# Optimization experiments

Hardware: AMD Instinct MI355X
Metric: run time of the kernel (lower is better)

Reference implementation:

```python
import math
import jax
import jax.numpy as jnp
from jax import lax

D_MODEL = 1024
BATCH = 4
SEQ = 4096
DEPTH = 4
DEC_BATCH = 128
DEC_SEQ = 8
PAST_LEN = 8192

F32 = jnp.float32
N_EVEN = (DEPTH + 1) // 2
N_ODD = DEPTH // 2
PLE_DIM = 256
NORM_EPS = 1e-6
MASK_NEG = -1e30
F_FLOOR = 1e-30
DEEPNORM_ALPHA = (2 * DEPTH) ** 0.25
DEEPNORM_BETA = (8 * DEPTH) ** -0.25

A_HEADS = 4
A_DK = 128
A_DV = 128
A_CONV = 4
A_CHUNK = 64
A_QK = A_HEADS * A_DK
A_VW = A_HEADS * A_DV
A_CONV_CH = 2 * A_QK + A_VW

B_HEADS = 8
B_KV_HEADS = 2
B_HD = 64
B_GROUP = B_HEADS // B_KV_HEADS
B_QW = B_HEADS * B_HD
B_KVW = B_KV_HEADS * B_HD
WINDOW = 128
ROT_DIM = B_HD // 4
ROPE_THETA = 500000.0

OFF_A_GATE = A_CONV_CH
OFF_A_DECAY = OFF_A_GATE + A_VW
OFF_A_BETA = OFF_A_DECAY + A_HEADS
OFF_B_Q = OFF_A_BETA + A_HEADS
OFF_B_K = OFF_B_Q + B_QW
OFF_B_V = OFF_B_K + B_KVW
OFF_B_GATE = OFF_B_V + B_KVW
EVEN_IN = OFF_B_GATE + B_QW
EVEN_SPLITS = (OFF_A_GATE, OFF_A_DECAY, OFF_A_BETA, OFF_B_Q, OFF_B_K, OFF_B_V, OFF_B_GATE)

C_HEADS = 8
C_DK = D_MODEL // C_HEADS
C_DV = D_MODEL // C_HEADS
C_CHUNK = 32
ODD_IN = 4 * D_MODEL


def layer_norm(x, g, b):
    xf = x.astype(F32)
    mu = jnp.mean(xf, -1, keepdims=True)
    xc = xf - mu
    var = jnp.mean(xc * xc, -1, keepdims=True)
    return (xc * lax.rsqrt(var + NORM_EPS) * g.astype(F32) + b.astype(F32)).astype(x.dtype)


def rms_norm(x, g):
    xf = x.astype(F32)
    return (xf * lax.rsqrt(jnp.mean(xf * xf, -1, keepdims=True) + NORM_EPS) * g.astype(F32)).astype(x.dtype)


def l2_normalize(t):
    tf = t.astype(F32)
    return (tf * lax.rsqrt(jnp.sum(tf * tf, -1, keepdims=True) + NORM_EPS)).astype(t.dtype)


def masked_exp(mask, d):
    return jnp.where(mask, jnp.exp(jnp.where(mask, d, 0.0)), 0.0)


def causal_conv(x, buf, w):
    l = x.shape[1]
    xp = jnp.concatenate([buf.astype(x.dtype), x], axis=1)
    y = sum(xp[:, j:j + l] * w[j] for j in range(A_CONV))
    return jax.nn.silu(y), xp[:, xp.shape[1] - (A_CONV - 1):]


def rotary(x, pos):
    inv = ROPE_THETA ** (-jnp.arange(0, ROT_DIM, 2, dtype=F32) / ROT_DIM)
    ang = pos.astype(F32)[:, None] * inv[None, :]
    cos = jnp.cos(ang)[None, :, None, :]
    sin = jnp.sin(ang)[None, :, None, :]
    xf = x.astype(F32)
    x1 = xf[..., :ROT_DIM // 2]
    x2 = xf[..., ROT_DIM // 2:ROT_DIM]
    rot = jnp.concatenate([x1 * cos - x2 * sin, x2 * cos + x1 * sin], -1).astype(x.dtype)
    return jnp.concatenate([rot, x[..., ROT_DIM:]], -1)


def pad_chunks(t, c, nc, l):
    t = jnp.pad(t, [(0, 0), (0, nc * c - l)] + [(0, 0)] * (t.ndim - 2))
    t = t.reshape((t.shape[0], nc, c) + t.shape[2:])
    return jnp.moveaxis(t, 3, 1)


def unchunk(o, l):
    nc, n, h, c, dv = o.shape
    return o.transpose(1, 0, 3, 2, 4).reshape(n, nc * c, h, dv)[:, :l]


def gated_delta_rule(q, k, v, g, beta, s0):
    n, l, h, dk = q.shape
    out_dtype = v.dtype
    c = min(A_CHUNK, l)
    nc = -(-l // c)
    q, k, v, g, beta = (pad_chunks(t.astype(F32), c, nc, l) for t in (q, k, v, g, beta))
    q = q * dk ** -0.5
    G = jnp.cumsum(g, axis=-1)
    idx = jnp.arange(c)
    causal = idx[:, None] >= idx[None, :]
    strict = idx[:, None] > idx[None, :]
    decay = masked_exp(causal, G[..., :, None] - G[..., None, :])
    kb = k * beta[..., None]
    a_mat = jnp.where(strict, jnp.einsum('nhcid,nhcjd->nhcij', kb, k) * decay, 0.0)
    eye = jnp.eye(c, dtype=F32)
    t_inv = lax.linalg.triangular_solve(a_mat + eye, jnp.broadcast_to(eye, a_mat.shape), left_side=True, lower=True)
    eG = jnp.exp(G)
    u = jnp.einsum('nhcij,nhcje->nhcie', t_inv, v * beta[..., None])
    w = jnp.einsum('nhcij,nhcjd->nhcid', t_inv, kb * eG[..., None])
    qk = jnp.einsum('nhcid,nhcjd->nhcij', q, k) * decay
    q_dec = q * eG[..., None]
    k_dec = k * jnp.exp(G[..., -1:] - G)[..., None]
    g_last = eG[..., -1]

    def step(s, xs):
        qk_c, q_c, k_c, u_c, w_c, gl = xs
        v_new = u_c - jnp.einsum('nhid,nhde->nhie', w_c, s)
        o = jnp.einsum('nhid,nhde->nhie', q_c, s) + jnp.einsum('nhij,nhje->nhie', qk_c, v_new)
        s = s * gl[..., None, None] + jnp.einsum('nhid,nhie->nhde', k_c, v_new)
        return s, o

    xs = tuple(jnp.moveaxis(t, 2, 0) for t in (qk, q_dec, k_dec, u, w, g_last))
    s, o = lax.scan(step, s0.astype(F32), xs)
    return unchunk(o, l).astype(out_dtype), s.astype(s0.dtype)


def hgrn2_recurrence(q, k, v, logf, s0):
    n, l, h, dk = q.shape
    out_dtype = v.dtype
    c = min(C_CHUNK, l)
    nc = -(-l // c)
    q, k, v, logf = (pad_chunks(t.astype(F32), c, nc, l) for t in (q, k, v, logf))
    q = q * dk ** -0.5
    G = jnp.cumsum(logf, axis=-2)
    idx = jnp.arange(c)
    causal = (idx[:, None] >= idx[None, :])[..., None]

    def step(s, xs):
        q_c, k_c, v_c, G_c = xs
        dec = masked_exp(causal, G_c[:, :, :, None, :] - G_c[:, :, None, :, :])
        a = jnp.einsum('nhid,nhijd,nhjd->nhij', q_c, dec, k_c)
        o = jnp.einsum('nhid,nhde->nhie', q_c * jnp.exp(G_c), s) + jnp.einsum('nhij,nhje->nhie', a, v_c)
        gl = G_c[:, :, -1]
        s = s * jnp.exp(gl)[..., None] + jnp.einsum('nhid,nhie->nhde', k_c * jnp.exp(gl[:, :, None] - G_c), v_c)
        return s, o

    xs = tuple(jnp.moveaxis(t, 2, 0) for t in (q, k, v, G))
    s, o = lax.scan(step, s0.astype(F32), xs)
    return unchunk(o, l).astype(out_dtype), s.astype(s0.dtype)


def sink_attention(q, k, v, mask, sinks):
    s = jnp.einsum('...qhgd,...khd->...hgqk', q, k).astype(F32) * B_HD ** -0.5
    s = jnp.where(mask, s, MASK_NEG)
    sink = sinks.astype(F32).reshape(B_KV_HEADS, B_GROUP, 1, 1)
    m = jnp.maximum(jnp.max(s, -1, keepdims=True), sink)
    p = jnp.where(mask, jnp.exp(s - m), 0.0)
    probs = p / (jnp.sum(p, -1, keepdims=True) + jnp.exp(sink - m))
    return jnp.einsum('...hgqk,...khd->...qhgd', probs.astype(v.dtype), v)


def swa_prompt(q, k, v, sinks):
    n, l = q.shape[:2]
    nb = l // WINDOW
    qb = q.reshape(n, nb, WINDOW, B_KV_HEADS, B_GROUP, B_HD)
    kb = k.reshape(n, nb, WINDOW, B_KV_HEADS, B_HD)
    vb = v.reshape(n, nb, WINDOW, B_KV_HEADS, B_HD)
    shift = lambda t: jnp.concatenate([jnp.zeros_like(t[:, :1]), t[:, :-1]], axis=1)
    kx = jnp.concatenate([shift(kb), kb], axis=2)
    vx = jnp.concatenate([shift(vb), vb], axis=2)
    qi = jnp.arange(WINDOW)[:, None] + WINDOW
    kj = jnp.arange(2 * WINDOW)[None, :]
    rel = qi - kj
    band = (rel >= 0) & (rel <= WINDOW)
    valid = (jnp.arange(nb)[:, None, None] > 0) | (kj >= WINDOW)[None]
    mask = (band[None] & valid)[:, None, None]
    return sink_attention(qb, kx, vx, mask, sinks).reshape(n, l, B_QW)


def swa_sample(q, k, v, k_buf, v_buf, sinks):
    n, l = q.shape[:2]
    kx = jnp.concatenate([k_buf.astype(k.dtype), k], axis=1)
    vx = jnp.concatenate([v_buf.astype(v.dtype), v], axis=1)
    qi = jnp.arange(l)[:, None] + WINDOW
    kj = jnp.arange(WINDOW + l)[None, :]
    rel = qi - kj
    mask = (rel >= 0) & (rel <= WINDOW)
    o = sink_attention(q.reshape(n, l, B_KV_HEADS, B_GROUP, B_HD), kx, vx, mask, sinks)
    return o.reshape(n, l, B_QW), kx[:, l:], vx[:, l:]


def even_mixer(x, pos, conv_buf, s0, win_k, win_v, w_in, conv_w, a_log, dt_bias, norm_g, sinks, w_out):
    n, l, _ = x.shape
    qkv_a, gate_a, a_in, b_in, q_b, k_b, v_b, gate_b = jnp.split(x @ w_in, EVEN_SPLITS, axis=-1)
    qkv_a, new_conv = causal_conv(qkv_a, conv_buf, conv_w)
    q_a, k_a, v_a = jnp.split(qkv_a, (A_QK, 2 * A_QK), axis=-1)
    q_a = l2_normalize(q_a.reshape(n, l, A_HEADS, A_DK))
    k_a = l2_normalize(k_a.reshape(n, l, A_HEADS, A_DK))
    v_a = v_a.reshape(n, l, A_HEADS, A_DV)
    log_decay = -jnp.exp(a_log.astype(F32)) * jax.nn.softplus(a_in.astype(F32) + dt_bias.astype(F32))
    beta = jax.nn.sigmoid(b_in.astype(F32))
    o_a, new_s = gated_delta_rule(q_a, k_a, v_a, log_decay, beta, s0)
    o_a = rms_norm(o_a, norm_g).reshape(n, l, A_VW) * jax.nn.silu(gate_a)
    q_b = rotary(q_b.reshape(n, l, B_HEADS, B_HD), pos)
    k_b = rotary(k_b.reshape(n, l, B_KV_HEADS, B_HD), pos)
    v_b = v_b.reshape(n, l, B_KV_HEADS, B_HD)
    if win_k is None:
        o_b = swa_prompt(q_b, k_b, v_b, sinks)
        new_k, new_v = k_b[:, l - WINDOW:], v_b[:, l - WINDOW:]
    else:
        o_b, new_k, new_v = swa_sample(q_b, k_b, v_b, win_k, win_v, sinks)
    o_b = o_b * jax.nn.silu(gate_b)
    y = jnp.concatenate([o_a, o_b], axis=-1) @ w_out
    return y, new_conv, new_s, new_k, new_v


def odd_mixer(x, s0, lb, w_in, norm_g, w_out):
    n, l, _ = x.shape
    q, f, i, gate = jnp.split(x @ w_in, 4, axis=-1)
    q = jax.nn.silu(q).reshape(n, l, C_HEADS, C_DK)
    zf = f.astype(F32)
    fg = lb + (1.0 - lb) * jax.nn.sigmoid(zf)
    logf = jnp.log(jnp.maximum(fg, F_FLOOR)).reshape(n, l, C_HEADS, C_DK)
    k = ((1.0 - lb) * jax.nn.sigmoid(-zf)).reshape(n, l, C_HEADS, C_DK)
    v = i.reshape(n, l, C_HEADS, C_DV)
    o, new_s = hgrn2_recurrence(q, k, v, logf, s0)
    o = rms_norm(o, norm_g).reshape(n, l, D_MODEL) * jax.nn.silu(gate)
    return o @ w_out, new_s


def post_layer(x, y, p, g, b, w_ple_proj, w_ple_gate):
    h = layer_norm(DEEPNORM_ALPHA * x + y, g, b)
# ... rest of the reference not shown
```

## Files before the change

kernel.hip:

```cpp
#include <hip/hip_runtime.h>
#include <hip/hip_cooperative_groups.h>
#include <cstdio>
namespace cg = cooperative_groups;
#include <stdint.h>
#include <math.h>

typedef unsigned short bf16_t;
typedef __attribute__((ext_vector_type(8))) short bf16x8;
typedef __attribute__((ext_vector_type(4))) float f32x4;

constexpr int D = 1024;
constexpr int NB = 4, SEQ = 4096, NS = 128, LS = 8;
constexpr int TP = NB * SEQ;
constexpr int TS = NS * LS;
constexpr int T = TP + TS;
constexpr int PLE = 256;
constexpr int EVEN_IN = 3336, EVEN_LD = 3456, ODD_LD = 4096;
constexpr int CONV_CH = 1536;
constexpr int C_QKV = 0, C_GA = 1536, C_QB = 2048, C_KB = 2560, C_VB = 2688, C_GB = 2816, C_AB = 3328;
constexpr float ALPHA = 1.681792830507429f;
constexpr float EPS = 1e-6f;

typedef __bf16 hw_bf16x2 __attribute__((ext_vector_type(2)));
typedef float hw_f32x2 __attribute__((ext_vector_type(2)));
__device__ __forceinline__ bf16_t f2bf(float f) { return __builtin_bit_cast(unsigned short, (__bf16)f); }
__device__ __forceinline__ unsigned pack_bf16(float lo, float hi) { const hw_f32x2 v = {lo, hi}; return __builtin_bit_cast(unsigned, __builtin_convertvector(v, hw_bf16x2)); }
__device__ __forceinline__ float4 unpack4(uint2 v) {
    float4 r; r.x = __uint_as_float(v.x << 16); r.y = __uint_as_float(v.x & 0xffff0000u); r.z = __uint_as_float(v.y << 16); r.w = __uint_as_float(v.y & 0xffff0000u); return r;
}
__device__ __forceinline__ void unpack8(const uint4 v, float (&f)[8]) {
    f[0] = __uint_as_float(v.x << 16); f[1] = __uint_as_float(v.x & 0xffff0000u); f[2] = __uint_as_float(v.y << 16); f[3] = __uint_as_float(v.y & 0xffff0000u);
    f[4] = __uint_as_float(v.z << 16); f[5] = __uint_as_float(v.z & 0xffff0000u); f[6] = __uint_as_float(v.w << 16); f[7] = __uint_as_float(v.w & 0xffff0000u);
}
__device__ __forceinline__ float bf2f(bf16_t h) { return __uint_as_float(((unsigned)h) << 16); }
__device__ __forceinline__ float sigmoidf_(float x) { return 1.0f / (1.0f + __expf(-x)); }
__device__ __forceinline__ float siluf_(float x) { return x / (1.0f + __expf(-x)); }
__device__ __forceinline__ float softplusf_(float x) { return fmaxf(x, 0.0f) + log1pf(__expf(-fabsf(x))); }

__shared__ __attribute__((aligned(16))) char g_smem[73728];

__device__ __forceinline__ int tid_opaque() { int t = threadIdx.x; asm volatile("" : "+v"(t)); return t; }

#define MEMFENCE() asm volatile("" ::: "memory")
#define LAUNDER(ptr) asm volatile("" : "+v"(ptr))

#define LAS __attribute__((address_space(3)))
__device__ __forceinline__ unsigned lds_base_addr() { return (unsigned)(size_t)(LAS char*)g_smem; }
__device__ __forceinline__ void glds16_asm(const void* gsrc, unsigned lds_dst) {
    unsigned keep;
    asm volatile("s_mov_b32 %0, m0\n\ts_mov_b32 m0, %2\n\ts_nop 0\n\tglobal_load_lds_dwordx4 %1, off\n\ts_mov_b32 m0, %0" : "=&s"(keep) : "v"(gsrc), "s"(lds_dst) : "memory");
}

struct Params {
    const float* x_prompt; const float* x_sample; const float* state_conv; const float* state_delta;
    const float* cache_k; const float* cache_v; const float* state_hgrn; const float* p_prompt; const float* p_sample;
    const float* w_in_even; const float* conv_w; const float* a_log; const float* dt_bias; const float* norm_a; const float* sinks;
    const float* w_out_even; const float* w_in_odd; const float* lb_raw; const float* norm_c; const float* w_out_odd;
    const float* ln_g; const float* ln_b; const float* w_ple_proj; const float* w_ple_gate;
    float* y_prompt; float* y_sample; float* conv_p; float* conv_s; float* delta_p; float* delta_s;
    float* wk_p; float* wk_s; float* wv_p; float* wv_s; float* hg_p; float* hg_s;
    bf16_t* wt_in_even; bf16_t* wt_out_even; bf16_t* wt_in_odd; bf16_t* wt_out_odd; bf16_t* wt_gate; bf16_t* wt_proj;
    bf16_t* p2; bf16_t* xb; bf16_t* qb; bf16_t* pb; bf16_t* proj; float* aux; float* rope;
    bf16_t* dnqkv; float* dngb; float* dno; bf16_t* qr; float* kr; bf16_t* krb; bf16_t* vT; bf16_t* kcat; bf16_t* vTcat; float* hgo; char* hgrec; char* hgv; char* dnrec; char* dnsp; float* dngl; unsigned* bar;
};

__device__ __forceinline__ int even_col_map(int n) {
    if (n < 2048) return n;
    if (n < 3328) return n + 8;
    if (n < 3336) return n - 3328 + 2048;
    return -1;
}
__device__ __forceinline__ void ph_transpose(const float* __restrict__ src, bf16_t* __restrict__ dst, int K, int Nsrc, int Ndst, int remap, char* smem, int bid, int nblk) {
    const int tidx = tid_opaque();
    float (*tile)[65] = (float (*)[65])smem;
    const int ntn = Ndst / 64, ntk = K / 64;
    for (int tIdx = bid; tIdx < ntn * ntk; tIdx += nblk) {
        const int tn = tIdx % ntn, tk = tIdx / ntn;
        const int n0 = tn * 64, k0 = tk * 64;
#pragma unroll
        for (int u = 0; u < 4; ++u) {
            const int e = tidx + 256 * u, kk = e >> 4, n4 = (e & 15) * 4;
            const int n = n0 + n4;
            const int sn = remap ? even_col_map(n) : n;
            float4 v = make_float4(0.f, 0.f, 0.f, 0.f);
            if (sn >= 0 && sn + 3 < Nsrc) v = *(const float4*)(src + (size_t)(k0 + kk) * Nsrc + sn);
            tile[kk][n4] = v.x; tile[kk][n4 + 1] = v.y; tile[kk][n4 + 2] = v.z; tile[kk][n4 + 3] = v.w;
        }
        __syncthreads();
#pragma unroll
        for (int u = 0; u < 2; ++u) {
            const int e = tidx + 256 * u, nn = e >> 3, kc = (e & 7) * 8;
            uint4 o;
// ... 162 lines not shown
        const int rl = rbase + RPP * i, row = row0 + rl, col = col0 + chunk * 8;
        const uint4 sv = *(const uint4*)(smem + rl * ELD + chunk * 16);
        if (EPI == 0) *(uint4*)(p.proj + (size_t)row * EVEN_LD + col) = sv;
        else if (EPI == 1) *(uint4*)(p.proj + (size_t)row * ODD_LD + col) = sv;
        else if (EPI == 3) *(uint4*)(p.p2 + (size_t)row * D + col) = sv;
        else {
            const float4 a0 = unpack4(make_uint2(sv.x, sv.y)), a1 = unpack4(make_uint2(sv.z, sv.w));
            if (EPI == 2) {
                uint4* xp = (uint4*)(p.xb + (size_t)row * D + col);
                const uint4 xv = *xp;
                const float4 x0 = unpack4(make_uint2(xv.x, xv.y)), x1 = unpack4(make_uint2(xv.z, xv.w));
                uint4 o;
                o.x = pack_bf16(ALPHA * x0.x + a0.x, ALPHA * x0.y + a0.y); o.y = pack_bf16(ALPHA * x0.z + a0.z, ALPHA * x0.w + a0.w);
                o.z = pack_bf16(ALPHA * x1.x + a1.x, ALPHA * x1.y + a1.y); o.w = pack_bf16(ALPHA * x1.z + a1.z, ALPHA * x1.w + a1.w);
                *xp = o;
            } else {
                const uint4 hv = *(const uint4*)(p.qb + (size_t)row * D + col);
                const uint4 pv = *(const uint4*)(p.p2 + (size_t)row * D + col);
                const float4 x0 = unpack4(make_uint2(hv.x, hv.y)), x1 = unpack4(make_uint2(hv.z, hv.w));
                const float4 p0 = unpack4(make_uint2(pv.x, pv.y)), p1 = unpack4(make_uint2(pv.z, pv.w));
                float4 o0, o1;
                o0.x = x0.x + sigmoidf_(a0.x) * p0.x; o0.y = x0.y + sigmoidf_(a0.y) * p0.y; o0.z = x0.z + sigmoidf_(a0.z) * p0.z; o0.w = x0.w + sigmoidf_(a0.w) * p0.w;
                o1.x = x1.x + sigmoidf_(a1.x) * p1.x; o1.y = x1.y + sigmoidf_(a1.y) * p1.y; o1.z = x1.z + sigmoidf_(a1.z) * p1.z; o1.w = x1.w + sigmoidf_(a1.w) * p1.w;
                if (layer == 3) {
                    float* yp = (row < TP) ? p.y_prompt + (size_t)row * D + col : p.y_sample + (size_t)(row - TP) * D + col;
                    *(float4*)yp = o0; *(float4*)(yp + 4) = o1;
                } else {
                    uint4 ob; ob.x = pack_bf16(o0.x, o0.y); ob.y = pack_bf16(o0.z, o0.w); ob.z = pack_bf16(o1.x, o1.y); ob.w = pack_bf16(o1.z, o1.w);
                    *(uint4*)(p.xb + (size_t)row * D + col) = ob;
                }
            }
        }
    }
}

__device__ __forceinline__ void gemm_mainloop_256(f32x4 (&acc)[8][4], const bf16_t* __restrict__ A, int lda, const bf16_t* __restrict__ Bt, int ldb,
                                                  int K, int row0, int col0, char* smem) {
    const int tidx = tid_opaque();
    const int lane = tidx & 63, wid = tidx >> 6;
    const int wr = wid >> 1, wc = wid & 1;
    const int nk = K / 32;
    const int schk = (lane & 3) ^ (2 * (lane >> 5));
    const bf16_t* gA = A + (size_t)(row0 + wid * 64 + (lane >> 2)) * lda + schk * 8;
    const bf16_t* gB = Bt + (size_t)(col0 + wid * 32 + (lane >> 2)) * ldb + schk * 8;
    const unsigned lA = __builtin_amdgcn_readfirstlane(lds_base_addr() + wid * 4096);
    const unsigned lB = __builtin_amdgcn_readfirstlane(lds_base_addr() + 16384 + wid * 2048);
#define GSTAGE2(stage, kt_) { const int k0_ = (kt_) * 32; const unsigned so_ = (stage) * 24576; \
        glds16_asm(gA + k0_, lA + so_); glds16_asm(gA + (size_t)16 * lda + k0_, lA + so_ + 1024); glds16_asm(gA + (size_t)32 * lda + k0_, lA + so_ + 2048); glds16_asm(gA + (size_t)48 * lda + k0_, lA + so_ + 3072); \
        glds16_asm(gB + k0_, lB + so_); glds16_asm(gB + (size_t)16 * ldb + k0_, lB + so_ + 1024); }
    const int fr = lane & 15, fq = lane >> 4;
    const int foff = fr * 64 + ((fq ^ (2 * (fr >> 3))) << 4);
    __syncthreads();
    GSTAGE2(0, 0);
    if (nk > 1) GSTAGE2(1, 1);
    int st = 0;
#pragma unroll 1
    for (int kt = 0; kt < nk; ++kt) {
        if (kt + 1 < nk) asm volatile("s_waitcnt vmcnt(6)" ::: "memory");
        else asm volatile("s_waitcnt vmcnt(0)" ::: "memory");
        __builtin_amdgcn_s_barrier();
        MEMFENCE();
        const int st2 = (st == 0) ? 2 : st - 1;
        if (kt + 2 < nk) GSTAGE2(st2, kt + 2);
        const char* sA = smem + st * 24576 + foff;
        const char* sB = sA + 16384;
        bf16x8 bfr[4];
#pragma unroll
        for (int n = 0; n < 4; ++n) bfr[n] = *(const bf16x8*)(sB + (wc * 64 + n * 16) * 64);
#pragma unroll
        for (int m = 0; m < 8; ++m) {
            const bf16x8 af = *(const bf16x8*)(sA + (wr * 128 + m * 16) * 64);
#pragma unroll
            for (int n = 0; n < 4; ++n)
                acc[m][n] = __builtin_amdgcn_mfma_f32_16x16x32_bf16(bfr[n], af, acc[m][n], 0, 0, 0);
        }
        st = (st == 2) ? 0 : st + 1;
    }
    asm volatile("s_waitcnt lgkmcnt(0)" ::: "memory");
    __syncthreads();
#undef GSTAGE2
}

template <int EPI>
__device__ __forceinline__ void gemm_tile_256(const Params& p, const bf16_t* __restrict__ A, const bf16_t* __restrict__ Bt, int K, int layer, int row0, int col0, char* smem) {
    constexpr int ELD = 272;
    const int tidx = tid_opaque();
    const int lane = tidx & 63, wid = tidx >> 6, wr = wid >> 1, wc = wid & 1;
    f32x4 acc[8][4];
#pragma unroll
    for (int m = 0; m < 8; ++m)
#pragma unroll
        for (int n = 0; n < 4; ++n) acc[m][n] = (f32x4){0.f, 0.f, 0.f, 0.f};
    gemm_mainloop_256(acc, A, K, Bt, K, K, row0, col0, smem);
    if (EPI == 0) {
        const int j = layer >> 1;
        if (col0 == C_AB || col0 < CONV_CH) {
#pragma unroll
            for (int m = 0; m < 8; ++m) {
                const int row = row0 + wr * 128 + m * 16 + (lane & 15);
#pragma unroll
                for (int n = 0; n < 4; ++n) {
                    const int col = col0 + wc * 64 + n * 16 + 4 * (lane >> 4);
                    const f32x4 v = acc[m][n];
                    if (col >= C_AB && col < C_AB + 8) *(float4*)(p.aux + (size_t)row * 8 + (col - C_AB)) = make_float4(v[0], v[1], v[2], v[3]);
                    if (col < CONV_CH) {
                        if (row < TP) {
                            const int b = row / SEQ, sq = row % SEQ;
                            if (sq >= SEQ - 3) *(float4*)(p.conv_p + (((size_t)j * NB + b) * 3 + (sq - (SEQ - 3))) * CONV_CH + col) = make_float4(v[0], v[1], v[2], v[3]);
                        } else {
                            const int r2 = row - TP, nn = r2 / LS, sq = r2 % LS;
                            if (sq >= LS - 3) *(float4*)(p.conv_s + (((size_t)j * NS + nn) * 3 + (sq - (LS - 3))) * CONV_CH + col) = make_float4(v[0], v[1], v[2], v[3]);
                        }
                    }
                }
            }
        }
    }
#pragma unroll
    for (int hf = 0; hf < 2; ++hf) {
        if (wr == hf) {
#pragma unroll
            for (int m = 0; m < 8; ++m) {
                const int r = m * 16 + (lane & 15);
#pragma unroll
                for (int n = 0; n < 4; ++n) {
                    const int c = wc * 64 + n * 16 + 4 * (lane >> 4);
                    uint2 o; o.x = pack_bf16(acc[m][n][0], acc[m][n][1]); o.y = pack_bf16(acc[m][n][2], acc[m][n][3]);
                    *(uint2*)(smem + r * ELD + c * 2) = o;
                }
// ... 484 lines not shown
            for (int kj = 0; kj < 2; ++kj) {
                const bf16x8 u0 = TFRAG(DN_R1, (2 * wid) * 16, kj), u1 = TFRAG(DN_R1, (2 * wid + 1) * 16, kj);
#pragma unroll
                for (int mt = 0; mt < 8; ++mt) {
                    const bf16x8 kd = TFRAG(DN_R3, mt * 16, kj);
                    acc[mt][0] = __builtin_amdgcn_mfma_f32_16x16x32_bf16(kd, u0, acc[mt][0], 0, 0, 0);
                    acc[mt][1] = __builtin_amdgcn_mfma_f32_16x16x32_bf16(kd, u1, acc[mt][1], 0, 0, 0);
                }
            }
#pragma unroll
            for (int mt = 0; mt < 8; ++mt)
#pragma unroll
                for (int a = 0; a < 2; ++a) {
                    uint2 o; o.x = pack_bf16(acc[mt][a][0], acc[mt][a][1]); o.y = pack_bf16(acc[mt][a][2], acc[mt][a][3]);
                    *(uint2*)(rec + DR_B + ((((2 * wid + a) * 8 + mt) * 64) + lane) * 8) = o;
                }
        }
        {
            bf16x8 qkf[2];
#pragma unroll
            for (int kj = 0; kj < 2; ++kj) qkf[kj] = *(const bf16x8*)(smem + DN_R4 + irow * 144 + (kj * 32 + 8 * q) * 2);
            f32x4 pq[8];
#pragma unroll
            for (int dt = 0; dt < 8; ++dt) {
                pq[dt] = (f32x4){0.f, 0.f, 0.f, 0.f};
#pragma unroll
                for (int kj = 0; kj < 2; ++kj) pq[dt] = __builtin_amdgcn_mfma_f32_16x16x32_bf16(TFRAG(DN_R2, dt * 16, kj), qkf[kj], pq[dt], 0, 0, 0);
            }
#pragma unroll
            for (int kk = 0; kk < 4; ++kk) {
                uint4* qp = (uint4*)(rec + DR_Q + (((wid * 4 + kk) * 64) + lane) * 16);
                const uint4 qv = *qp;
                const float4 lo = unpack4(make_uint2(qv.x, qv.y)), hi = unpack4(make_uint2(qv.z, qv.w));
                uint4 o;
                o.x = pack_bf16(lo.x - pq[2 * kk][0], lo.y - pq[2 * kk][1]);
                o.y = pack_bf16(lo.z - pq[2 * kk][2], lo.w - pq[2 * kk][3]);
                o.z = pack_bf16(hi.x - pq[2 * kk + 1][0], hi.y - pq[2 * kk + 1][1]);
                o.w = pack_bf16(hi.z - pq[2 * kk + 1][2], hi.w - pq[2 * kk + 1][3]);
                *qp = o;
            }
#pragma unroll
            for (int et = 0; et < 8; ++et) {
                f32x4 po = {0.f, 0.f, 0.f, 0.f};
#pragma unroll
                for (int kj = 0; kj < 2; ++kj) po = __builtin_amdgcn_mfma_f32_16x16x32_bf16(TFRAG(DN_R1, et * 16, kj), qkf[kj], po, 0, 0, 0);
                uint2 o; o.x = pack_bf16(po[0], po[1]); o.y = pack_bf16(po[2], po[3]);
                *(uint2*)(rec + DR_O + (((wid * 8 + et) * 64) + lane) * 8) = o;
            }
        }
#undef TFRAG
    }
}

__device__ __forceinline__ void ph_dn_scan(const Params& p, int j, char* smem) {
    const int tidx = tid_opaque();
    const int lane = tidx & 63, wid = tidx >> 6, n = lane & 15, q = lane >> 4;
    const unsigned lbase = __builtin_amdgcn_readfirstlane(lds_base_addr() + wid * 1024);
    for (int item = blockIdx.x; item < 32; item += gridDim.x) {
        const int st = item >> 1, et = (item & 1) * 4 + wid;
        const int b = st >> 2, h = st & 3;
        f32x4 acc[8];
#pragma unroll
        for (int mt = 0; mt < 8; ++mt) acc[mt] = (f32x4){0.f, 0.f, 0.f, 0.f};
        const char* rec = p.dnrec + (size_t)st * 64 * DR_SIZE;
        const char* nsrc = rec + DR_N + tidx * 16;
        char* sp = p.dnsp + (size_t)st * 64 * 32768 + (et >> 1) * 8192 + (et & 1) * 1024 + lane * 16;
        const char* brec = rec + DR_B + (size_t)et * 8 * 512 + lane * 8;
        __syncthreads();
#pragma unroll
        for (int k = 0; k < 8; ++k) glds16_asm(nsrc + k * 4096, lbase + k * 4096);
        uint2 bcur[8];
#pragma unroll
        for (int mt = 0; mt < 8; ++mt) bcur[mt] = *(const uint2*)(brec + mt * 512);
        float gl = p.dngl[st * 64];
        asm volatile("s_waitcnt vmcnt(0)" ::: "memory");
        __syncthreads();
#pragma unroll 1
        for (int c = 0; c < 64; ++c) {
            const char* slot = smem + (c & 1) * 32768;
            bf16x8 sB[4];
#pragma unroll
            for (int kk = 0; kk < 4; ++kk) {
                const f32x4 lo = acc[2 * kk], hi = acc[2 * kk + 1];
                uint4 cu;
                cu.x = pack_bf16(lo[0], lo[1]); cu.y = pack_bf16(lo[2], lo[3]); cu.z = pack_bf16(hi[0], hi[1]); cu.w = pack_bf16(hi[2], hi[3]);
                sB[kk] = __builtin_bit_cast(bf16x8, cu);
                *(uint4*)(sp + (size_t)c * 32768 + kk * 2048) = cu;
            }
#pragma unroll
            for (int mt = 0; mt < 8; ++mt) {
                const float4 b0 = unpack4(bcur[mt]);
                acc[mt][0] = gl * acc[mt][0] + b0.x; acc[mt][1] = gl * acc[mt][1] + b0.y; acc[mt][2] = gl * acc[mt][2] + b0.z; acc[mt][3] = gl * acc[mt][3] + b0.w;
            }
            {
                const int cn = (c + 1 < 64) ? c + 1 : c;
                const char* nb = brec + (size_t)cn * DR_SIZE;
#pragma unroll
                for (int mt = 0; mt < 8; ++mt) bcur[mt] = *(const uint2*)(nb + mt * 512);
                gl = p.dngl[st * 64 + cn];
                if (c + 1 < 64) {
                    const unsigned dst = lbase + ((c + 1) & 1) * 32768;
#pragma unroll
                    for (int k = 0; k < 8; ++k) glds16_asm(nsrc + (size_t)(c + 1) * DR_SIZE + k * 4096, dst + k * 4096);
                }
            }
#pragma unroll
            for (int mt = 0; mt < 8; ++mt) {
                f32x4 c0 = acc[mt];
#pragma unroll
                for (int kk = 0; kk < 4; ++kk) {
                    const bf16x8 nf = *(const bf16x8*)(slot + ((mt * 4 + kk) * 64 + lane) * 16);
// ... 499 lines not shown
            w.y = pack_bf16(qa.z * __builtin_amdgcn_exp2f(ga.z), qa.w * __builtin_amdgcn_exp2f(ga.w));
            w.z = pack_bf16(qb_.x * __builtin_amdgcn_exp2f(gb_.x), qb_.y * __builtin_amdgcn_exp2f(gb_.y));
            w.w = pack_bf16(qb_.z * __builtin_amdgcn_exp2f(gb_.z), qb_.w * __builtin_amdgcn_exp2f(gb_.w));
            *(uint4*)(rec + REC_Q + sidx * 16) = w;
        }
        if (wid == 0) {
            f32x4 acc = {0.f, 0.f, 0.f, 0.f};
            const int r = lane & 15, kg = lane >> 4;
#pragma unroll
            for (int kk = 0; kk < 4; ++kk) {
                const int chn = kk * 4 + kg;
                const bf16x8 a = *(const bf16x8*)(sQh + r * 128 + ((chn ^ (r & 7)) << 3));
                const bf16x8 bb = *(const bf16x8*)(sKh + r * 128 + ((chn ^ (r & 7)) << 3));
                acc = __builtin_amdgcn_mfma_f32_16x16x32_bf16(a, bb, acc, 0, 0, 0);
            }
#pragma unroll
            for (int rr = 0; rr < 4; ++rr) sA[(16 + 4 * kg + rr) * 33 + r] = acc[rr];
        }
        {
            const int sl = tidx & 7;
#pragma unroll 1
            for (int pidx = tidx >> 3; pidx < 272; pidx += 32) {
                const int blk2 = pidx >= 136, tt = pidx - (blk2 ? 136 : 0);
                int r = (int)((__builtin_sqrtf(8.0f * tt + 1.0f) - 1.0f) * 0.5f);
                if ((r + 1) * (r + 2) / 2 <= tt) ++r;
                if (r * (r + 1) / 2 > tt) --r;
                const int cidx = tt - r * (r + 1) / 2;
                const int i = blk2 * 16 + r, jr = blk2 * 16 + cidx;
                float sum = 0.f;
#pragma unroll
                for (int u = 0; u < 4; ++u) {
                    const float4 qa = *(const float4*)(sQ + i * 132 + sl * 16 + u * 4), gi = *(const float4*)(sG + i * 132 + sl * 16 + u * 4);
                    const float4 kq = *(const float4*)(sK + jr * 132 + sl * 16 + u * 4), g = *(const float4*)(sG + jr * 132 + sl * 16 + u * 4);
                    sum += qa.x * kq.x * __builtin_amdgcn_exp2f(gi.x - g.x);
                    sum += qa.y * kq.y * __builtin_amdgcn_exp2f(gi.y - g.y);
                    sum += qa.z * kq.z * __builtin_amdgcn_exp2f(gi.z - g.z);
                    sum += qa.w * kq.w * __builtin_amdgcn_exp2f(gi.w - g.w);
                }
                sum += __shfl_xor(sum, 1); sum += __shfl_xor(sum, 2); sum += __shfl_xor(sum, 4);
                if (sl == 0) sA[i * 33 + jr] = sum;
            }
        }
        __syncthreads();
        if (tidx < 128) {
            const int mt = tidx >> 6, ln = tidx & 63, r = ln & 15, kg = ln >> 4;
            const float* ap = sA + (mt * 16 + r) * 33 + kg * 8;
            uint4 w;
            w.x = pack_bf16(ap[0], ap[1]); w.y = pack_bf16(ap[2], ap[3]); w.z = pack_bf16(ap[4], ap[5]); w.w = pack_bf16(ap[6], ap[7]);
            *(uint4*)(rec + REC_A + tidx * 16) = w;
        }
    }
}

__device__ __forceinline__ void ph_hg_scan(const Params& p, int j, char* smem) {
    const int tidx = tid_opaque();
    const int lane = tidx & 63, wid = tidx >> 6, n = lane & 15, q = lane >> 4;
    const unsigned lbase = __builtin_amdgcn_readfirstlane(lds_base_addr() + wid * 1024);
    for (int item = blockIdx.x; item < 64; item += gridDim.x) {
        const int st = item >> 1, et = (item & 1) * 4 + wid;
        const int b = st >> 3, h = st & 7;
        f32x4 acc[8];
#pragma unroll
        for (int mt = 0; mt < 8; ++mt) acc[mt] = (f32x4){0.f, 0.f, 0.f, 0.f};
        const char* rec = p.hgrec + (size_t)st * 128 * REC_SIZE + tidx * 16;
        const char* vrec = p.hgv + (size_t)st * 128 * 8192 + tidx * 16;
        __syncthreads();
#pragma unroll
        for (int k = 0; k < 5; ++k) glds16_asm(rec + k * 4096, lbase + k * 4096);
#pragma unroll
        for (int k = 0; k < 2; ++k) glds16_asm(vrec + k * 4096, lbase + REC_V + k * 4096);
        asm volatile("s_waitcnt vmcnt(0)" ::: "memory");
        __syncthreads();
        f32x4 po[2];
        po[0] = (f32x4){0.f, 0.f, 0.f, 0.f}; po[1] = (f32x4){0.f, 0.f, 0.f, 0.f};
#pragma unroll 1
        for (int c = 0; c <= 128; ++c) {
            if (c > 0) {
                const int tc = b * SEQ + (c - 1) * 32;
#pragma unroll
                for (int mt = 0; mt < 2; ++mt)
#pragma unroll
                    for (int rr = 0; rr < 4; ++rr) p.hgo[(size_t)(tc + mt * 16 + 4 * q + rr) * D + h * 128 + et * 16 + n] = po[mt][rr];
            }
            if (c == 128) break;
            MEMFENCE();
            if (c + 1 < 128) {
                const unsigned dst = lbase + ((c + 1) & 1) * HG_SLOT;
#pragma unroll
                for (int k = 0; k < 5; ++k) glds16_asm(rec + (size_t)(c + 1) * REC_SIZE + k * 4096, dst + k * 4096);
#pragma unroll
                for (int k = 0; k < 2; ++k) glds16_asm(vrec + (size_t)(c + 1) * 8192 + k * 4096, dst + REC_V + k * 4096);
            }
            const char* slot = smem + (c & 1) * HG_SLOT;
            const bf16x8 vf = *(const bf16x8*)(slot + REC_V + et * 1024 + lane * 16);
            bf16x8 sB[4];
#pragma unroll
            for (int kk = 0; kk < 4; ++kk) {
                const f32x4 lo = acc[2 * kk], hi = acc[2 * kk + 1];
                uint4 cu;
                cu.x = pack_bf16(lo[0], lo[1]); cu.y = pack_bf16(lo[2], lo[3]); cu.z = pack_bf16(hi[0], hi[1]); cu.w = pack_bf16(hi[2], hi[3]);
                sB[kk] = __builtin_bit_cast(bf16x8, cu);
            }
#pragma unroll
            for (int mt = 0; mt < 2; ++mt) {
                const bf16x8 af = *(const bf16x8*)(slot + REC_A + (mt * 64 + lane) * 16);
                f32x4 o0 = {0.f, 0.f, 0.f, 0.f};
#pragma unroll
                for (int kk = 0; kk < 4; ++kk) {
                    const bf16x8 qf = *(const bf16x8*)(slot + REC_Q + ((mt * 4 + kk) * 64 + lane) * 16);
                    o0 = __builtin_amdgcn_mfma_f32_16x16x32_bf16(qf, sB[kk], o0, 0, 0, 0);
                }
// ... 94 lines not shown
#pragma unroll
            for (int d4 = 0; d4 < 32; ++d4) {
                const float4 qv = *(const float4*)(sb + d4 * 4), kv = *(const float4*)(sb + 128 + d4 * 4);
                kS += kv.x * S[d4 * 4] + kv.y * S[d4 * 4 + 1] + kv.z * S[d4 * 4 + 2] + kv.w * S[d4 * 4 + 3];
                qS += qv.x * S[d4 * 4] + qv.y * S[d4 * 4 + 1] + qv.z * S[d4 * 4 + 2] + qv.w * S[d4 * 4 + 3];
                if ((d4 & 3) == 3) asm volatile("" : "+v"(kS), "+v"(qS) :: "memory");
            }
            const float a = __expf(g);
            const float vn = beta * (v - a * kS);
            p.dno[(size_t)ts * 512 + h * 128 + e] = 0.08838834764831845f * (a * qS + qk * vn);
#pragma unroll
            for (int d4 = 0; d4 < 32; ++d4) {
                const float4 kv = *(const float4*)(sb + 128 + d4 * 4);
                S[d4 * 4] = a * S[d4 * 4] + kv.x * vn; S[d4 * 4 + 1] = a * S[d4 * 4 + 1] + kv.y * vn;
                S[d4 * 4 + 2] = a * S[d4 * 4 + 2] + kv.z * vn; S[d4 * 4 + 3] = a * S[d4 * 4 + 3] + kv.w * vn;
                if ((d4 & 3) == 3) asm volatile("" : "+v"(S[d4 * 4 + 3]) :: "memory");
            }
        }
        float* so = p.delta_s + (((size_t)j * NS + nn) * 4 + h) * 128 * 128 + e;
#pragma unroll
        for (int d = 0; d < 128; ++d) so[(size_t)d * 128] = S[d];
    }
}

__device__ __forceinline__ void ph_hg_post(const Params& p, int j) {
    const int tidx = tid_opaque();
    const int lane = tidx & 63, grp = lane >> 4, l16 = lane & 15;
    const int wave = blockIdx.x * 4 + (tidx >> 6), nw = gridDim.x * 4;
    const float4 nc0 = *(const float4*)(p.norm_c + j * 128 + l16 * 8), nc1 = *(const float4*)(p.norm_c + j * 128 + l16 * 8 + 4);
    for (int it = wave; it < T * 2; it += nw) {
        const int item = it * 4 + grp, t = item >> 3, h = item & 7;
        const float* op = p.hgo + (size_t)t * D + h * 128 + l16 * 8;
        const float4 a0 = *(const float4*)op, a1 = *(const float4*)(op + 4);
        const uint4 gv = *(const uint4*)(p.proj + (size_t)t * ODD_LD + 3072 + h * 128 + l16 * 8);
        float ss = a0.x * a0.x + a0.y * a0.y + a0.z * a0.z + a0.w * a0.w + a1.x * a1.x + a1.y * a1.y + a1.z * a1.z + a1.w * a1.w;
        ss += __shfl_xor(ss, 1); ss += __shfl_xor(ss, 2); ss += __shfl_xor(ss, 4); ss += __shfl_xor(ss, 8);
        const float r = rsqrtf(ss * (1.0f / 128.0f) + EPS);
        const float4 g0 = unpack4(make_uint2(gv.x, gv.y)), g1 = unpack4(make_uint2(gv.z, gv.w));
        uint4 o;
        o.x = pack_bf16(a0.x * r * nc0.x * siluf_(g0.x), a0.y * r * nc0.y * siluf_(g0.y));
        o.y = pack_bf16(a0.z * r * nc0.z * siluf_(g0.z), a0.w * r * nc0.w * siluf_(g0.w));
        o.z = pack_bf16(a1.x * r * nc1.x * siluf_(g1.x), a1.y * r * nc1.y * siluf_(g1.y));
        o.w = pack_bf16(a1.z * r * nc1.z * siluf_(g1.z), a1.w * r * nc1.w * siluf_(g1.w));
        *(uint4*)(p.qb + (size_t)t * D + h * 128 + l16 * 8) = o;
    }
}

#define XB_TMO      128
#define XB_XCNT(j)  (256  + 64 * (j))
#define XB_XSUB(j)  (1280 + 64 * (j))
#define XB_XGEN(j)  (2304 + 64 * (j))
#define XB_TOP      3328
#define XB_TOPGEN   3392
#define XCD_BAR_WORDS 3456
#define XB_SPIN_CAP (1u << 20)
__device__ __forceinline__ unsigned xb_ld(unsigned* p)              { return __hip_atomic_load(p, __ATOMIC_RELAXED, __HIP_MEMORY_SCOPE_AGENT); }
__device__ __forceinline__ unsigned xb_add(unsigned* p, unsigned v) { return __hip_atomic_fetch_add(p, v, __ATOMIC_RELAXED, __HIP_MEMORY_SCOPE_AGENT); }
__device__ __forceinline__ unsigned xb_xcc_id() { return (unsigned)__builtin_amdgcn_s_getreg((3 << 11) | 20) & 0xFu; }
#define XB_SPIN(cond, bar) do { unsigned _sp = 0; while (cond) { __builtin_amdgcn_s_sleep(1); \
    if ((++_sp & 255u) == 0u) { if (xb_ld(&(bar)[XB_TMO])) break; if (_sp > XB_SPIN_CAP) { atomicAdd(&(bar)[XB_TMO], 1u); break; } } } } while (0)
struct XcdBarrier { unsigned* bar; unsigned x, nloc, nx, rank, even; };

__device__ __forceinline__ XcdBarrier xcd_setup(unsigned* bar, char* smem) {
    XcdBarrier b; b.bar = bar; b.x = xb_xcc_id();
    volatile unsigned* st = (volatile unsigned*)smem;
    if (threadIdx.x == 0) {
        st[2] = xb_add(&bar[XB_XCNT(b.x)], 1u);
        const unsigned G = gridDim.x;
        unsigned sum, cnt, mine, sp = 0u;
        for (;;) {
            sum = 0u; cnt = 0u; mine = 0u;
#pragma unroll
            for (unsigned jx = 0; jx < 16; ++jx) { const unsigned c = xb_ld(&bar[XB_XCNT(jx)]); sum += c; cnt += (c > 0u) ? 1u : 0u; mine = (jx == b.x) ? c : mine; }
            if (sum == G) break;
            __builtin_amdgcn_s_sleep(1);
            if ((++sp & 255u) == 0u) { if (xb_ld(&bar[XB_TMO])) break; if (sp > XB_SPIN_CAP) { atomicAdd(&bar[XB_TMO], 1u); break; } }
        }
        st[0] = mine > 0u ? mine : 1u; st[1] = cnt > 0u ? cnt : 1u;
        unsigned ev = (sum == G && cnt == 8u) ? 1u : 0u;
#pragma unroll
        for (unsigned jx = 0; jx < 16; ++jx) { const unsigned c = xb_ld(&bar[XB_XCNT(jx)]); if (c != 0u && c * 8u != G) ev = 0u; }
        st[3] = ev;
    }
    __syncthreads();
    b.nloc = __builtin_amdgcn_readfirstlane(st[0]); b.nx = __builtin_amdgcn_readfirstlane(st[1]); b.rank = __builtin_amdgcn_readfirstlane(st[2]); b.even = __builtin_amdgcn_readfirstlane(st[3]);
    __syncthreads();
    return b;
}

__device__ __forceinline__ void xcd_barrier(const XcdBarrier& b) {
    asm volatile("s_waitcnt vmcnt(0)" ::: "memory");
    __syncthreads();
    if (threadIdx.x == 0) {
        unsigned* bar = b.bar;
        __builtin_amdgcn_s_waitcnt(0);
        const unsigned nloc = b.nloc, nx = b.nx;
        const unsigned old = xb_add(&bar[XB_XSUB(b.x)], 1u);
        const unsigned gen = old / nloc;
        if (old + 1u == (gen + 1u) * nloc) {
            __builtin_amdgcn_fence(__ATOMIC_RELEASE, "agent");
            asm volatile("s_waitcnt vmcnt(0)" ::: "memory");
            const unsigned og = xb_add(&bar[XB_TOP], 1u);
            const unsigned tg = og / nx;
            if (og + 1u == (tg + 1u) * nx) xb_add(&bar[XB_TOPGEN], 1u);
            else XB_SPIN(xb_ld(&bar[XB_TOPGEN]) == tg, bar);
            __builtin_amdgcn_fence(__ATOMIC_ACQUIRE, "agent");
            xb_add(&bar[XB_XGEN(b.x)], 1u);
            asm volatile("s_waitcnt vmcnt(0)" ::: "memory");
        } else {
            XB_SPIN(xb_ld(&bar[XB_XGEN(b.x)]) == gen, bar);
            __builtin_amdgcn_fence(__ATOMIC_ACQUIRE, "agent");
            asm volatile("s_waitcnt vmcnt(0)" ::: "memory");
        }
    }
    __syncthreads();
}

template <int LAYER>
__device__ __forceinline__ void run_layer(const Params& p, const XcdBarrier& xb, const TileCtx& tc, char* smem) {
    constexpr int layer = LAYER;
    constexpr int j = LAYER >> 1;
        if constexpr ((LAYER & 1) == 0) {
            ph_gemm_in<0>(p, p.xb, p.wt_in_even + (size_t)j * EVEN_LD * D, EVEN_LD, D, layer, smem);
            ph_conv_p(p, layer);
            xcd_barrier(xb);
            ph_dn_prep(p, j, smem);
            ph_dn_pre(p, j);
            ph_swa_pre(p, j);
            ph_swa_prep2(p, j, smem);
            xcd_barrier(xb);
            if (blockIdx.x < 32) ph_dn_scan(p, j, smem);
            else { const int bid = __builtin_amdgcn_readfirstlane((int)blockIdx.x - 32), nbk = __builtin_amdgcn_readfirstlane((int)gridDim.x - 32); ph_dn_rec2(p, j, smem, bid, nbk); ph_swa_attn2(p, j, bid, nbk);
                   TileCtx ts; ts.x = -1; ts.lb = bid; ts.nlb = nbk;
                   ph_gemm<3>(p, ts, p.pb, p.wt_proj + (size_t)layer * D * PLE, D, PLE, layer, smem);
                   if (LAYER == 0) ph_weights(p, 1, smem, bid, nbk); }
            xcd_barrier(xb);
            ph_dn_out(p, j);
            ph_dn_post(p, j);
            xcd_barrier(xb);
            ph_gemm<2>(p, tc, p.qb, p.wt_out_even + (size_t)j * D * D, D, D, layer, smem);
        } else {
            ph_gemm_in<1>(p, p.xb, p.wt_in_odd + (size_t)j * ODD_LD * D, ODD_LD, D, layer, smem);
            ph_conv_p(p, layer);
            xcd_barrier(xb);
            ph_hg_prep(p, j, smem);
            xcd_barrier(xb);
            if (blockIdx.x < 64) ph_hg_scan(p, j, smem);
            else {
                const int bid = __builtin_amdgcn_readfirstlane((int)blockIdx.x - 64), nbk = __builtin_amdgcn_readfirstlane((int)gridDim.x - 64);
                TileCtx ts; ts.x = -1; ts.lb = bid; ts.nlb = nbk;
                ph_hg_rec2(p, j, smem, bid, nbk);
                ph_gemm<3>(p, ts, p.pb, p.wt_proj + (size_t)layer * D * PLE, D, PLE, layer, smem);
                if (LAYER == 1) { ph_weights(p, 2, smem, bid, nbk); ph_weights(p, 3, smem, bid, nbk); }
            }
            xcd_barrier(xb);
            ph_hg_post(p, j);
            xcd_barrier(xb);
            ph_gemm<2>(p, tc, p.qb, p.wt_out_odd + (size_t)j * D * D, D, D, layer, smem);
        }
        xcd_barrier(xb);
        ph_layernorm(p, layer, smem);
        xcd_barrier(xb);
        ph_gemm<4>(p, tc, p.qb, p.wt_gate + (size_t)layer * D * D, D, D, layer, smem);
        if (layer < 3) xcd_barrier(xb);
}

__global__ void __launch_bounds__(256, 2) mega(Params p) {
    char* smem = g_smem;
    const XcdBarrier xb = xcd_setup(p.bar, smem);
    ph_weights(p, 0, smem, blockIdx.x, gridDim.x);
    ph_prep_act(p);
    xcd_barrier(xb);
    TileCtx tc;
    if (xb.even) { tc.x = (int)xb.x; tc.lb = (int)xb.rank; tc.nlb = (int)xb.nloc; }
    else { tc.x = blockIdx.x & 7; tc.lb = blockIdx.x >> 3; tc.nlb = gridDim.x >> 3; }
    run_layer<0>(p, xb, tc, smem);
    run_layer<1>(p, xb, tc, smem);
    run_layer<2>(p, xb, tc, smem);
    run_layer<3>(p, xb, tc, smem);
}

static inline size_t align_up(size_t x) { return (x + 255) & ~(size_t)255; }

extern "C" void kernel_launch(void* const* d_in, const int* in_sizes, int n_in, void* d_out, int out_size, void* d_ws, size_t ws_size, hipStream_t stream) {
    Params p{};
    p.x_prompt = (const float*)d_in[0]; p.x_sample = (const float*)d_in[1]; p.state_conv = (const float*)d_in[2]; p.state_delta = (const float*)d_in[3];
    p.cache_k = (const float*)d_in[4]; p.cache_v = (const float*)d_in[5]; p.state_hgrn = (const float*)d_in[6]; p.p_prompt = (const float*)d_in[7]; p.p_sample = (const float*)d_in[8];
    p.w_in_even = (const float*)d_in[9]; p.conv_w = (const float*)d_in[10]; p.a_log = (const float*)d_in[11]; p.dt_bias = (const float*)d_in[12]; p.norm_a = (const float*)d_in[13];
    p.sinks = (const float*)d_in[14]; p.w_out_even = (const float*)d_in[15]; p.w_in_odd = (const float*)d_in[16]; p.lb_raw = (const float*)d_in[17]; p.norm_c = (const float*)d_in[18];
    p.w_out_odd = (const float*)d_in[19]; p.ln_g = (const float*)d_in[20]; p.ln_b = (const float*)d_in[21]; p.w_ple_proj = (const float*)d_in[22]; p.w_ple_gate = (const float*)d_in[23];
    float* o = (float*)d_out;
    p.y_prompt = o; o += (size_t)TP * D;
    p.y_sample = o; o += (size_t)TS * D;
    p.conv_p = o; o += (size_t)2 * NB * 3 * CONV_CH;
    p.conv_s = o; o += (size_t)2 * NS * 3 * CONV_CH;
    p.delta_p = o; o += (size_t)2 * NB * 4 * 128 * 128;
    p.delta_s = o; o += (size_t)2 * NS * 4 * 128 * 128;
    p.wk_p = o; o += (size_t)2 * NB * 128 * 128;
    p.wk_s = o; o += (size_t)2 * NS * 128 * 128;
    p.wv_p = o; o += (size_t)2 * NB * 128 * 128;
    p.wv_s = o; o += (size_t)2 * NS * 128 * 128;
    p.hg_p = o; o += (size_t)2 * NB * 8 * 128 * 128;
    p.hg_s = o; o += (size_t)2 * NS * 8 * 128 * 128;

    char* w = (char*)d_ws; size_t off = 0;
    auto carve = [&](size_t bytes) { char* r = w + off; off += align_up(bytes); return r; };
    p.wt_in_even = (bf16_t*)carve((size_t)2 * EVEN_LD * D * 2);
    p.wt_out_even = (bf16_t*)carve((size_t)2 * D * D * 2);
    p.wt_in_odd = (bf16_t*)carve((size_t)2 * ODD_LD * D * 2);
    p.wt_out_odd = (bf16_t*)carve((size_t)2 * D * D * 2);
    p.wt_gate = (bf16_t*)carve((size_t)4 * D * D * 2);
    p.wt_proj = (bf16_t*)carve((size_t)4 * D * PLE * 2);
    p.p2 = (bf16_t*)carve((size_t)T * D * 2);
    p.xb = (bf16_t*)carve((size_t)T * D * 2);
    p.qb = (bf16_t*)carve((size_t)T * D * 2);
    p.pb = (bf16_t*)carve((size_t)T * PLE * 2);
    p.proj = (bf16_t*)carve((size_t)T * ODD_LD * 2);
    p.aux = (float*)carve((size_t)T * 8 * 4);
    p.rope = (float*)carve((size_t)(SEQ + LS) * 16 * 4);
    p.bar = (unsigned*)carve((size_t)XCD_BAR_WORDS * 4);
    char* scr = w + off;
    {
        size_t o2 = 0;
        auto c2 = [&](size_t bytes) { char* r = scr + o2; o2 += align_up(bytes); return r; };
        p.dnqkv = (bf16_t*)c2((size_t)TS * CONV_CH * 2);
// ... 30 lines not shown
```

Measured before the change: 2.984 ms.

## Assign scan roles one per CU and shrink GEMM pipeline to double buffer

Each block reads its hardware CU id at setup and counts co-resident blocks per CU through global atomics. When every CU holds exactly two blocks, the long serial DeltaNet and HGRN scans are placed on one block per CU, and the co-resident block does recurrence, attention and projection work. The GEMM mainloop drops from a three-stage to a two-stage LDS pipeline with a full vmcnt(0) wait each step, and shared memory shrinks from 72KB to 64KB. The aim is to stop two scans contending for the same CU and to ease LDS pressure, at the cost of less load/compute overlap in the GEMMs and more barrier-area atomics.

Result: no change. 2.953 ms (-1.1%).

```diff
diff --git a/kernel.hip b/kernel.hip
--- a/kernel.hip
+++ b/kernel.hip
@@ -37,7 +37,7 @@
 __device__ __forceinline__ float siluf_(float x) { return x / (1.0f + __expf(-x)); }
 __device__ __forceinline__ float softplusf_(float x) { return fmaxf(x, 0.0f) + log1pf(__expf(-fabsf(x))); }
 
-__shared__ __attribute__((aligned(16))) char g_smem[73728];
+__shared__ __attribute__((aligned(16))) char g_smem[65536];
 
 __device__ __forceinline__ int tid_opaque() { int t = threadIdx.x; asm volatile("" : "+v"(t)); return t; }
 
@@ -306,17 +306,13 @@
     const int foff = fr * 64 + ((fq ^ (2 * (fr >> 3))) << 4);
     __syncthreads();
     GSTAGE2(0, 0);
-    if (nk > 1) GSTAGE2(1, 1);
-    int st = 0;
 #pragma unroll 1
     for (int kt = 0; kt < nk; ++kt) {
-        if (kt + 1 < nk) asm volatile("s_waitcnt vmcnt(6)" ::: "memory");
-        else asm volatile("s_waitcnt vmcnt(0)" ::: "memory");
+        asm volatile("s_waitcnt vmcnt(0)" ::: "memory");
         __builtin_amdgcn_s_barrier();
         MEMFENCE();
-        const int st2 = (st == 0) ? 2 : st - 1;
-        if (kt + 2 < nk) GSTAGE2(st2, kt + 2);
-        const char* sA = smem + st * 24576 + foff;
+        if (kt + 1 < nk) GSTAGE2((kt + 1) & 1, kt + 1);
+        const char* sA = smem + (kt & 1) * 24576 + foff;
         const char* sB = sA + 16384;
         bf16x8 bfr[4];
 #pragma unroll
@@ -328,7 +324,6 @@
             for (int n = 0; n < 4; ++n)
                 acc[m][n] = __builtin_amdgcn_mfma_f32_16x16x32_bf16(bfr[n], af, acc[m][n], 0, 0, 0);
         }
-        st = (st == 2) ? 0 : st + 1;
     }
     asm volatile("s_waitcnt lgkmcnt(0)" ::: "memory");
     __syncthreads();
@@ -919,11 +914,11 @@
     }
 }
 
-__device__ __forceinline__ void ph_dn_scan(const Params& p, int j, char* smem) {
+__device__ __forceinline__ void ph_dn_scan(const Params& p, int j, char* smem, int item0) {
     const int tidx = tid_opaque();
     const int lane = tidx & 63, wid = tidx >> 6, n = lane & 15, q = lane >> 4;
     const unsigned lbase = __builtin_amdgcn_readfirstlane(lds_base_addr() + wid * 1024);
-    for (int item = blockIdx.x; item < 32; item += gridDim.x) {
+    for (int item = item0; item < 32; item += gridDim.x) {
         const int st = item >> 1, et = (item & 1) * 4 + wid;
         const int b = st >> 2, h = st & 3;
         f32x4 acc[8];
@@ -1529,11 +1524,11 @@
     }
 }
 
-__device__ __forceinline__ void ph_hg_scan(const Params& p, int j, char* smem) {
+__device__ __forceinline__ void ph_hg_scan(const Params& p, int j, char* smem, int item0) {
     const int tidx = tid_opaque();
     const int lane = tidx & 63, wid = tidx >> 6, n = lane & 15, q = lane >> 4;
     const unsigned lbase = __builtin_amdgcn_readfirstlane(lds_base_addr() + wid * 1024);
-    for (int item = blockIdx.x; item < 64; item += gridDim.x) {
+    for (int item = item0; item < 64; item += gridDim.x) {
         const int st = item >> 1, et = (item & 1) * 4 + wid;
         const int b = st >> 3, h = st & 7;
         f32x4 acc[8];
@@ -1734,19 +1729,31 @@
 #define XB_XGEN(j)  (2304 + 64 * (j))
 #define XB_TOP      3328
 #define XB_TOPGEN   3392
-#define XCD_BAR_WORDS 3456
+#define XB_CUCNT    3456
+#define XB_CUIDX    7552
+#define XB_NA       11648
+#define XB_BAD      11649
+#define XCD_BAR_WORDS 11712
 #define XB_SPIN_CAP (1u << 20)
 __device__ __forceinline__ unsigned xb_ld(unsigned* p)              { return __hip_atomic_load(p, __ATOMIC_RELAXED, __HIP_MEMORY_SCOPE_AGENT); }
 __device__ __forceinline__ unsigned xb_add(unsigned* p, unsigned v) { return __hip_atomic_fetch_add(p, v, __ATOMIC_RELAXED, __HIP_MEMORY_SCOPE_AGENT); }
 __device__ __forceinline__ unsigned xb_xcc_id() { return (unsigned)__builtin_amdgcn_s_getreg((3 << 11) | 20) & 0xFu; }
 #define XB_SPIN(cond, bar) do { unsigned _sp = 0; while (cond) { __builtin_amdgcn_s_sleep(1); \
     if ((++_sp & 255u) == 0u) { if (xb_ld(&(bar)[XB_TMO])) break; if (_sp > XB_SPIN_CAP) { atomicAdd(&(bar)[XB_TMO], 1u); break; } } } } while (0)
-struct XcdBarrier { unsigned* bar; unsigned x, nloc, nx, rank, even; };
+__device__ __forceinline__ unsigned xb_cu_key() { return (unsigned)__builtin_amdgcn_s_getreg((7 << 11) | (8 << 6) | 4) & 0xFFu; }
+struct XcdBarrier { unsigned* bar; unsigned x, nloc, nx, rank, even, cukey; int dn_item, dn_bid, hg_item, hg_bid, hg_nbk; };
 
 __device__ __forceinline__ XcdBarrier xcd_setup(unsigned* bar, char* smem) {
     XcdBarrier b; b.bar = bar; b.x = xb_xcc_id();
     volatile unsigned* st = (volatile unsigned*)smem;
     if (threadIdx.x == 0) {
+        {
+            const unsigned key = b.x * 256u + xb_cu_key();
+            const unsigned r = xb_add(&bar[XB_CUCNT + key], 1u);
+            if (r == 0u) { const unsigned ia = xb_add(&bar[XB_NA], 1u); xb_add(&bar[XB_CUIDX + key], ia + 1u); }
+            else if (r >= 2u) xb_add(&bar[XB_BAD], 1u);
+            st[4] = key; st[5] = r;
+        }
         st[2] = xb_add(&bar[XB_XCNT(b.x)], 1u);
         const unsigned G = gridDim.x;
         unsigned sum, cnt, mine, sp = 0u;
@@ -1766,6 +1773,8 @@
     }
     __syncthreads();
     b.nloc = __builtin_amdgcn_readfirstlane(st[0]); b.nx = __builtin_amdgcn_readfirstlane(st[1]); b.rank = __builtin_amdgcn_readfirstlane(st[2]); b.even = __builtin_amdgcn_readfirstlane(st[3]);
+    b.cukey = __builtin_amdgcn_readfirstlane(st[4]) | (__builtin_amdgcn_readfirstlane(st[5]) << 16);
+    b.dn_item = b.dn_bid = b.hg_item = b.hg_bid = b.hg_nbk = 0;
     __syncthreads();
     return b;
 }
@@ -1798,6 +1807,25 @@
     __syncthreads();
 }
 
+__device__ __forceinline__ void xcd_roles(XcdBarrier& b, char* smem) {
+    volatile unsigned* st = (volatile unsigned*)smem;
+    const unsigned key = b.cukey & 0xFFFFu, r = b.cukey >> 16;
+    if (threadIdx.x == 0) { st[0] = xb_ld(&b.bar[XB_CUIDX + key]); st[1] = xb_ld(&b.bar[XB_NA]); st[2] = xb_ld(&b.bar[XB_BAD]); }
+    __syncthreads();
+    const int ia = (int)__builtin_amdgcn_readfirstlane(st[0]) - 1, nA = (int)__builtin_amdgcn_readfirstlane(st[1]), bad = (int)__builtin_amdgcn_readfirstlane(st[2]);
+    __syncthreads();
+    const int G = gridDim.x;
+    const bool paired = (bad == 0) && (nA * 2 == G) && (nA >= 64) && (ia >= 0) && (r < 2u);
+    if (paired) {
+        b.dn_item = (r == 0u && ia < 32) ? ia : -1; b.dn_bid = (r != 0u) ? ia : nA + (ia - 32);
+        b.hg_item = (r == 0u && ia < 64) ? ia : -1; b.hg_bid = (ia < 64) ? -1 : ((r == 0u) ? ia - 64 : (nA - 64) + (ia - 64));
+        b.hg_nbk = G - 128;
+    } else {
+        b.dn_item = ((int)blockIdx.x < 32) ? (int)blockIdx.x : -1; b.dn_bid = (int)blockIdx.x - 32;
+        b.hg_item = ((int)blockIdx.x < 64) ? (int)blockIdx.x : -1; b.hg_bid = (int)blockIdx.x - 64; b.hg_nbk = G - 64;
+    }
+}
+
 template <int LAYER>
 __device__ __forceinline__ void run_layer(const Params& p, const XcdBarrier& xb, const TileCtx& tc, char* smem) {
     constexpr int layer = LAYER;
@@ -1811,8 +1839,8 @@
             ph_swa_pre(p, j);
             ph_swa_prep2(p, j, smem);
             xcd_barrier(xb);
-            if (blockIdx.x < 32) ph_dn_scan(p, j, smem);
-            else { const int bid = __builtin_amdgcn_readfirstlane((int)blockIdx.x - 32), nbk = __builtin_amdgcn_readfirstlane((int)gridDim.x - 32); ph_dn_rec2(p, j, smem, bid, nbk); ph_swa_attn2(p, j, bid, nbk);
+            if (xb.dn_item >= 0) ph_dn_scan(p, j, smem, xb.dn_item);
+            else { const int bid = __builtin_amdgcn_readfirstlane(xb.dn_bid), nbk = __builtin_amdgcn_readfirstlane((int)gridDim.x - 32); ph_dn_rec2(p, j, smem, bid, nbk); ph_swa_attn2(p, j, bid, nbk);
                    TileCtx ts; ts.x = -1; ts.lb = bid; ts.nlb = nbk;
                    ph_gemm<3>(p, ts, p.pb, p.wt_proj + (size_t)layer * D * PLE, D, PLE, layer, smem);
                    if (LAYER == 0) ph_weights(p, 1, smem, bid, nbk); }
@@ -1827,9 +1855,9 @@
             xcd_barrier(xb);
             ph_hg_prep(p, j, smem);
             xcd_barrier(xb);
-            if (blockIdx.x < 64) ph_hg_scan(p, j, smem);
-            else {
-                const int bid = __builtin_amdgcn_readfirstlane((int)blockIdx.x - 64), nbk = __builtin_amdgcn_readfirstlane((int)gridDim.x - 64);
+            if (xb.hg_item >= 0) ph_hg_scan(p, j, smem, xb.hg_item);
+            else if (xb.hg_bid >= 0) {
+                const int bid = __builtin_amdgcn_readfirstlane(xb.hg_bid), nbk = __builtin_amdgcn_readfirstlane(xb.hg_nbk);
                 TileCtx ts; ts.x = -1; ts.lb = bid; ts.nlb = nbk;
                 ph_hg_rec2(p, j, smem, bid, nbk);
                 ph_gemm<3>(p, ts, p.pb, p.wt_proj + (size_t)layer * D * PLE, D, PLE, layer, smem);
@@ -1849,10 +1877,11 @@
 
 __global__ void __launch_bounds__(256, 2) mega(Params p) {
     char* smem = g_smem;
-    const XcdBarrier xb = xcd_setup(p.bar, smem);
+    XcdBarrier xb = xcd_setup(p.bar, smem);
     ph_weights(p, 0, smem, blockIdx.x, gridDim.x);
     ph_prep_act(p);
     xcd_barrier(xb);
+    xcd_roles(xb, smem);
     TileCtx tc;
     if (xb.even) { tc.x = (int)xb.x; tc.lb = (int)xb.rank; tc.nlb = (int)xb.nloc; }
     else { tc.x = blockIdx.x & 7; tc.lb = blockIdx.x >> 3; tc.nlb = gridDim.x >> 3; }
```
